# Performance work log

Hardware: AMD Instinct MI355X
Metric: run time of the kernel (lower is better)

Reference implementation:

```python
import math
import jax
import jax.numpy as jnp
from jax import lax

D_MODEL = 1024
BATCH = 8
SEQ = 4096
DEPTH = 4

MEM_LEN = 256
MAX_POS_OFFSET = 4096

DN_HEADS = 4
DN_HEAD_DIM = 128
DN_KEY_DIM = DN_HEADS * DN_HEAD_DIM
DN_QKV_DIM = 3 * DN_KEY_DIM
DN_CONV = 4
DN_CHUNK = 64

SW_HEADS = 8
SW_HEAD_DIM = 64
SW_DIM = SW_HEADS * SW_HEAD_DIM
SW_BRANCHES = ((128, 1), (512, 4), (2048, 16))
SW_BLOCK = 128
ROPE_THETA = 10000.0

IN_SPLITS = (DN_QKV_DIM, DN_KEY_DIM, DN_HEADS, DN_HEADS, SW_DIM, SW_DIM, SW_DIM)
HYB_IN = sum(IN_SPLITS)
HYB_MIX = DN_KEY_DIM + SW_DIM

S5_GROUP = 16
S5_GROUPS = D_MODEL // S5_GROUP
S5_STATE = 64

X_HEADS = 4
X_HEAD_DIM = D_MODEL // X_HEADS

FFN_HIDDEN = -(-8 * D_MODEL // (3 * 256)) * 256

N_EVEN = (DEPTH + 1) // 2
N_ODD = DEPTH // 2
DEEPNORM_ALPHA = (2 * DEPTH) ** 0.25
DEEPNORM_BETA = (8 * DEPTH) ** -0.25
LN_EPS = 1e-5
RMS_EPS = 1e-6


def _split_points(sizes):
    pts, acc = [], 0
    for s in sizes[:-1]:
        acc += s
        pts.append(acc)
    return pts


def layer_norm(x, g, b):
    xf = x.astype(jnp.float32)
    mu = xf.mean(-1, keepdims=True)
    var = jnp.square(xf - mu).mean(-1, keepdims=True)
    return (xf - mu) * lax.rsqrt(var + LN_EPS) * g.astype(jnp.float32) + b.astype(jnp.float32)


def post_norm(h, sub, g, b):
    return layer_norm(DEEPNORM_ALPHA * h.astype(jnp.float32) + sub.astype(jnp.float32), g, b).astype(h.dtype)


def rms_norm(x, g):
    xf = x.astype(jnp.float32)
    return xf * lax.rsqrt(jnp.mean(xf * xf, -1, keepdims=True) + RMS_EPS) * g.astype(jnp.float32)


def l2_normalize(x):
    xf = x.astype(jnp.float32)
    return xf * lax.rsqrt(jnp.sum(xf * xf, -1, keepdims=True) + RMS_EPS)


def causal_depthwise_conv(x, w):
    k, c = w.shape
    return lax.conv_general_dilated(
        x, w.astype(x.dtype)[:, None, :], window_strides=(1,), padding=[(k - 1, 0)],
        dimension_numbers=('NWC', 'WIO', 'NWC'), feature_group_count=c)


def rope(x, pos):
    d = x.shape[-1]
    inv_freq = ROPE_THETA ** (-jnp.arange(0, d, 2, dtype=jnp.float32) / d)
    ang = pos.astype(jnp.float32)[..., None] * inv_freq
    cos, sin = jnp.cos(ang)[:, :, None, :], jnp.sin(ang)[:, :, None, :]
    xf = x.astype(jnp.float32)
    x1, x2 = xf[..., : d // 2], xf[..., d // 2:]
    return jnp.concatenate([x1 * cos - x2 * sin, x2 * cos + x1 * sin], -1).astype(x.dtype)


def gated_delta_rule(q, k, v, g, beta):
    bsz, s, h, dk = q.shape
    dv = v.shape[-1]
    c = DN_CHUNK
    n = s // c

    def chunk(t):
        return t.reshape(bsz, n, c, h, -1).transpose(0, 3, 1, 2, 4)

    q = chunk(q) * (dk ** -0.5)
    k = chunk(k)
    v = chunk(v)
    g = jnp.cumsum(chunk(g[..., None])[..., 0], axis=-1)
    beta = chunk(beta[..., None])[..., 0]
    causal = jnp.tril(jnp.ones((c, c), dtype=bool))
    strict = jnp.tril(jnp.ones((c, c), dtype=bool), -1)
    decay = jnp.exp(jnp.where(causal, g[..., :, None] - g[..., None, :], -jnp.inf))
    k_beta = k * beta[..., None]
    lower = jnp.where(strict, jnp.einsum('bhnid,bhnjd->bhnij', k_beta, k), 0.0) * decay
    eye = jnp.eye(c, dtype=jnp.float32)
    rhs = jnp.concatenate([v * beta[..., None], k_beta * jnp.exp(g)[..., None]], axis=-1)
    sol = lax.linalg.triangular_solve(lower + eye, rhs, left_side=True, lower=True,
                                      unit_diagonal=True)
    u, w = sol[..., :dv], sol[..., dv:]
    intra = jnp.einsum('bhnid,bhnjd->bhnij', q, k) * decay
    q_dec = q * jnp.exp(g)[..., None]
    g_last = g[..., -1]
    k_dec = k * jnp.exp(g_last[..., None] - g)[..., None]

    def step(state, inp):
        q_c, w_c, u_c, k_c, a_c, gl = inp
        v_new = u_c - jnp.einsum('bhcd,bhde->bhce', w_c, state)
        out = (jnp.einsum('bhcd,bhde->bhce', q_c, state)
               + jnp.einsum('bhij,bhje->bhie', a_c, v_new))
        state = state * jnp.exp(gl)[..., None, None] + jnp.einsum('bhcd,bhce->bhde', k_c, v_new)
        return state, out

    xs = tuple(jnp.moveaxis(t, 2, 0) for t in (q_dec, w, u, k_dec, intra, g_last))
    state0 = jnp.zeros((bsz, h, dk, dv), jnp.float32)
    _, out = lax.scan(step, state0, xs)
    return out.transpose(1, 0, 3, 2, 4).reshape(bsz, s, h, dv)


def gated_deltanet(qkv, z, b_logit, a_logit, conv_w, a_log, dt_bias, norm_g):
    bsz, s, _ = qkv.shape
    qkv = jax.nn.silu(causal_depthwise_conv(qkv, conv_w))
    q, k, v = jnp.split(qkv, [DN_KEY_DIM, 2 * DN_KEY_DIM], axis=-1)
    heads = lambda t: t.reshape(bsz, s, DN_HEADS, DN_HEAD_DIM)
    q = l2_normalize(heads(q))
    k = l2_normalize(heads(k))
    v = heads(v).astype(jnp.float32)
    beta = jax.nn.sigmoid(b_logit.astype(jnp.float32))
    g = -jnp.exp(a_log.astype(jnp.float32)) * jax.nn.softplus(
        a_logit.astype(jnp.float32) + dt_bias.astype(jnp.float32))
    o = gated_delta_rule(q, k, v, g, beta)
    o = rms_norm(o, norm_g) * jax.nn.silu(heads(z).astype(jnp.float32))
    return o.reshape(bsz, s, DN_KEY_DIM)


def dilated_branch(q, k, v, window, dilation):
    bsz, s, h, d = q.shape
    steps = window // dilation
    span = dilation * SW_BLOCK
    s_pad = -(-s // span) * span
    length = s_pad // dilation
    nb = length // SW_BLOCK

    def to_blocks(t):
        t = jnp.pad(t, ((0, 0), (0, s_pad - s), (0, 0), (0, 0)))
        t = t.reshape(bsz, length, dilation, h, -1).transpose(0, 2, 1, 3, 4)
        return t.reshape(bsz, dilation, nb, SW_BLOCK, h, -1)

    def with_prev(t):
        prev = jnp.pad(t, ((0, 0), (0, 0), (1, 0), (0, 0), (0, 0), (0, 0)))[:, :, :-1]
        return jnp.concatenate([prev, t], axis=3)

    def from_blocks(t):
        t = t.reshape(bsz, dilation, length, h, -1).transpose(0, 2, 1, 3, 4)
        return t.reshape(bsz, s_pad, h, -1)[:, :s]

    qb = to_blocks(q)
    kw = with_prev(to_blocks(k))
    vw = with_prev(to_blocks(v))
    scores = jnp.einsum('brnqhd,brnkhd->brnhqk', qb, kw,
                        preferred_element_type=jnp.float32) * (d ** -0.5)
    qi = jnp.arange(SW_BLOCK)[:, None] + SW_BLOCK
    kj = jnp.arange(2 * SW_BLOCK)[None, :]
    dist = qi - kj
    blk = jnp.arange(nb)[:, None, None]
    valid = (dist >= 0) & (dist <= steps) & (blk * SW_BLOCK + kj - SW_BLOCK >= 0)
    scores = jnp.where(valid[None, None, :, None], scores, -jnp.inf)
    m = scores.max(-1, keepdims=True)
    p = jnp.exp(scores - m)
    l = p.sum(-1)
    o = jnp.einsum('brnhqk,brnkhd->brnqhd', p, vw.astype(jnp.float32))
    o = o / jnp.swapaxes(l, -1, -2)[..., None]
    lse = jnp.swapaxes(m[..., 0] + jnp.log(l), -1, -2)
    return from_blocks(o), from_blocks(lse[..., None])[..., 0]


def dilated_attention(q, k, v, pos):
    q = rope(q, pos)
    k = rope(k, pos)
    outs, lses = [], []
    for window, dilation in SW_BRANCHES:
        o, lse = dilated_branch(q, k, v, window, dilation)
        outs.append(o)
        lses.append(lse)
    wts = jax.nn.softmax(jnp.stack(lses), axis=0)[..., None]
    return jnp.sum(jnp.stack(outs) * wts, axis=0)


def delta_dilated_mixer(h, positions, w_in, conv_w, a_log, dt_bias, norm_g, w_out):
    bsz, s, _ = h.shape
    proj = h @ w_in
    dn_qkv, dn_z, dn_b, dn_a, sw_q, sw_k, sw_v = jnp.split(proj, _split_points(IN_SPLITS), axis=-1)
    a_out = gated_deltanet(dn_qkv, dn_z, dn_b, dn_a, conv_w, a_log, dt_bias, norm_g)
    heads = lambda t: t.reshape(bsz, s, SW_HEADS, SW_HEAD_DIM)
    b_out = dilated_attention(heads(sw_q), heads(sw_k), heads(sw_v), positions).reshape(bsz, s, SW_DIM)
    mixed = jnp.concatenate([a_out, b_out], axis=-1).astype(h.dtype)
    return mixed @ w_out


def _lin_rec_combine(e1, e2):
    a1, b1 = e1
    a2, b2 = e2
    return a1 * a2, a2 * b1 + b2


def s5_mixer(u, a_re, a_im, log_dt, b_re, b_im, c_re, c_im, d_skip, w_o, w_g):
    bsz, s, d = u.shape
    uf = u.astype(jnp.float32)
    ug = uf.reshape(bsz, s, S5_GROUPS, S5_GROUP)
    f32 = jnp.float32
    a = lax.complex(a_re.astype(f32), a_im.astype(f32))
    dt = jnp.exp(log_dt.astype(f32))[:, None]
    a_bar = jnp.exp(a * dt)
    b_bar = ((a_bar - 1.0) / a)[..., None] * lax.complex(b_re.astype(f32), b_im.astype(f32))
    bu = jnp.einsum('gph,bsgh->bsgp', b_bar, ug.astype(jnp.complex64))
    a_seq = jnp.broadcast_to(a_bar, (1, s) + a_bar.shape)
    _, states = lax.associative_scan(_lin_rec_combine, (a_seq, bu), axis=1)
    y = (jnp.einsum('ghp,bsgp->bsgh', c_re.astype(f32), states.real)
         - jnp.einsum('ghp,bsgp->bsgh', c_im.astype(f32), states.imag))
    y = y.reshape(bsz, s, d) + d_skip.astype(f32) * uf
    hid = jax.nn.gelu(y).astype(u.dtype)
    return (hid @ w_o) * jax.nn.sigmoid(hid @ w_g)


def memory_cross_attention(h, mem, wq, wk, wv, wo):
    bsz, s, _ = h.shape
    m = mem.shape[1]
    q = (h @ wq).reshape(bsz, s, X_HEADS, X_HEAD_DIM)
    k = (mem @ wk).reshape(bsz, m, X_HEADS, X_HEAD_DIM)
    v = (mem @ wv).reshape(bsz, m, X_HEADS, X_HEAD_DIM)
    scores = jnp.einsum('bqhd,bkhd->bhqk', q, k, preferred_element_type=jnp.float32) * (X_HEAD_DIM ** -0.5)
    p = jax.nn.softmax(scores, axis=-1)
    o = jnp.einsum('bhqk,bkhd->bqhd', p, v.astype(jnp.float32)).reshape(bsz, s, D_MODEL)
    return o.astype(h.dtype) @ wo


def swiglu(h, wg, wu, wd):
    return (jax.nn.silu(h @ wg) * (h @ wu)) @ wd


def setup_inputs(seed: int = 0) -> dict:
    key = jax.random.key(seed)
    keys = iter(jax.random.split(key, 48))
    f32 = jnp.float32

    def nrm(shape, scale):
        return jax.random.normal(next(keys), shape, f32) * scale

    def uni(shape, lo, hi):
        return jax.random.uniform(next(keys), shape, f32, lo, hi)

    def gain(shape):
        return 1.0 + nrm(shape, 0.02)
# ... rest of the reference not shown
```

## Files before the change

### kernel.hip

```cpp
#include <hip/hip_runtime.h>
#include <hip/hip_cooperative_groups.h>
#include <cstdio>
namespace cg = cooperative_groups;
#ifndef USE_XATTN_MFMA
#define USE_XATTN_MFMA 1
#endif
#ifndef USE_S5_GEMM
#define USE_S5_GEMM 1
#endif
#ifndef USE_DIL_MFMA
#define USE_DIL_MFMA 1
#endif

typedef unsigned short bf16_t;
using bf16x8 = __attribute__((ext_vector_type(8))) short;
using f32x4 = __attribute__((ext_vector_type(4))) float;
#define DI __device__ __forceinline__

constexpr int T_ = 32768, S_ = 4096;
constexpr size_t MiB = (size_t)1 << 20;
constexpr size_t SZ_SQ = (size_t)1024 * 1024, SZ_WIN = (size_t)3712 * 1024, SZ_GLU = (size_t)2048 * 1024,
                 SZ_GU = (size_t)5632 * 1024, SZ_WD = (size_t)1024 * 2816;
constexpr size_t SZ_COMMON = 4 * SZ_SQ + SZ_GU + SZ_WD;
constexpr size_t W_EVEN0 = 4 * SZ_COMMON;
// ... 156 lines not shown
  for (int i = 0; i < 4; ++i) { ra0[i] = aload(m0 + lrow + 32 * i, 0, lkc); rb0[i] = bload(n0 + lrow + 32 * i, 0, lkc); }
#pragma unroll
  for (int i = 0; i < 4; ++i) { ra1[i] = aload(m0 + lrow + 32 * i, 1, lkc); rb1[i] = bload(n0 + lrow + 32 * i, 1, lkc); }
#pragma unroll
  for (int i = 0; i < 4; ++i) {
    *(uint4*)(As + (lrow + 32 * i) * LDT + lkc) = ra0[i];
    *(uint4*)(Bs + (lrow + 32 * i) * LDT + lkc) = rb0[i];
  }
  __syncthreads();
  auto compute = [&](int cur) {
    const bf16_t* Ab = As + cur * 128 * LDT; const bf16_t* Bb = Bs + cur * 128 * LDT;
#pragma unroll
    for (int kk = 0; kk < 2; ++kk) {
      bf16x8 a[4], b[4];
#pragma unroll
      for (int mt = 0; mt < 4; ++mt) a[mt] = *(const bf16x8*)(Ab + (wm * 64 + mt * 16 + l15) * LDT + kk * 32 + quad * 8);
#pragma unroll
      for (int nt = 0; nt < 4; ++nt) b[nt] = *(const bf16x8*)(Bb + (wn * 64 + nt * 16 + l15) * LDT + kk * 32 + quad * 8);
#pragma unroll
      for (int mt = 0; mt < 4; ++mt)
#pragma unroll
        for (int nt = 0; nt < 4; ++nt) acc[mt][nt] = __builtin_amdgcn_mfma_f32_16x16x32_bf16(b[nt], a[mt], acc[mt][nt], 0, 0, 0);
    }
  };
  for (int ks = 0; ks < nks; ks += 2) {
    if (ks + 2 < nks) {
#pragma unroll
      for (int i = 0; i < 4; ++i) { ra0[i] = aload(m0 + lrow + 32 * i, ks + 2, lkc); rb0[i] = bload(n0 + lrow + 32 * i, ks + 2, lkc); }
    }
    compute(0);
#pragma unroll
    for (int i = 0; i < 4; ++i) {
      *(uint4*)(As + 128 * LDT + (lrow + 32 * i) * LDT + lkc) = ra1[i];
      *(uint4*)(Bs + 128 * LDT + (lrow + 32 * i) * LDT + lkc) = rb1[i];
    }
    __syncthreads();
    if (ks + 3 < nks) {
#pragma unroll
      for (int i = 0; i < 4; ++i) { ra1[i] = aload(m0 + lrow + 32 * i, ks + 3, lkc); rb1[i] = bload(n0 + lrow + 32 * i, ks + 3, lkc); }
    }
    compute(1);
    if (ks + 2 < nks) {
#pragma unroll
      for (int i = 0; i < 4; ++i) {
        *(uint4*)(As + (lrow + 32 * i) * LDT + lkc) = ra0[i];
        *(uint4*)(Bs + (lrow + 32 * i) * LDT + lkc) = rb0[i];
      }
    }
    __syncthreads();
  }
  epi(acc, m0 + wm * 64, n0 + wn * 64);
}

template <class F>
DI void for_tiles(int mtiles, int ntiles, F f) {
  const int xcd = BID() & 7, slot = BID() >> 3, nslot = GDIM() >> 3;
  const int per = (mtiles >> 3) * ntiles;
  for (int w = slot; w < per; w += nslot) {
    int mi = w / ntiles, ni = w - mi * ntiles;
    f((mi * 8 + xcd), ni);
  }
}

#define EPI_LOOP for (int mt = 0; mt < 4; ++mt) for (int nt = 0; nt < 4; ++nt) for (int r = 0; r < 4; ++r)

DI void epi_resid(const Params& p, f32x4 (&acc)[4][4], int rb, int cb) {
  const int lane = TID() & 63, l15 = lane & 15, quad = lane >> 4;
#pragma unroll
  for (int mt = 0; mt < 4; ++mt)
#pragma unroll
    for (int nt = 0; nt < 4; ++nt) {
      float4* ptr = (float4*)(p.out + (size_t)(rb + mt * 16 + l15) * 1024 + cb + nt * 16 + quad * 4);
      float4 h = *ptr;
      h.x = ALPHA * h.x + acc[mt][nt][0]; h.y = ALPHA * h.y + acc[mt][nt][1]; h.z = ALPHA * h.z + acc[mt][nt][2]; h.w = ALPHA * h.w + acc[mt][nt][3];
      *ptr = h;
    }
}
DI void epi_bf16(bf16_t* dst, int ld, f32x4 (&acc)[4][4], int rb, int cb) {
  const int lane = TID() & 63, l15 = lane & 15, quad = lane >> 4;
#pragma unroll
  for (int mt = 0; mt < 4; ++mt)
#pragma unroll
    for (int nt = 0; nt < 4; ++nt) {
      u32x2 v; v[0] = pack2(acc[mt][nt][0], acc[mt][nt][1]); v[1] = pack2(acc[mt][nt][2], acc[mt][nt][3]);
      *(u32x2*)(dst + (size_t)(rb + mt * 16 + l15) * ld + cb + nt * 16 + quad * 4) = v;
    }
}

struct PlainLoad {
  const bf16_t* base; int ld;
  DI uint4 operator()(int row, int ks, int kc) const { return *(const uint4*)((const char*)base + (unsigned)((row * ld + ks * 64 + kc) * 2)); }
};

DI void phase_proj(const Params& p, int i, bf16_t* smem) {
  const bf16_t* W = (const bf16_t*)(p.ws + OFF_W) + W_EVEN0 + (size_t)i * (SZ_WIN + SZ_SQ);
  PlainLoad al{(const bf16_t*)(p.ws + OFF_HB), 1024}, bl{W, 1024};
  bf16_t* dnqkv = (bf16_t*)(p.ws + OFF_DNQKV); bf16_t* z = (bf16_t*)(p.ws + OFF_Z);
  bf16_t* swq = (bf16_t*)(p.ws + OFF_SWQ); bf16_t* swk = (bf16_t*)(p.ws + OFF_SWK); bf16_t* swv = (bf16_t*)(p.ws + OFF_SWV);
  float* logit = (float*)(p.ws + OFF_LOGIT);
  const float* rc = (const float*)(p.ws + OFF_ROPE); const float* rs = rc + (size_t)T_ * 32;
  for_tiles(256, 29, [&](int mi, int ni) {
    gemm_tile(mi * 128, ni * 128, 16, al, bl, [&](f32x4 (&acc)[4][4], int rb, int cb) {
      const int lane = TID() & 63, l15 = lane & 15, quad = lane >> 4;
      if (cb < 1536) epi_bf16(dnqkv, 1536, acc, rb, cb);
      else if (cb < 2048) epi_bf16(z, 512, acc, rb, cb - 1536);
      else if (cb < 3072) {
        bf16_t* dst = (cb < 2560) ? swq : swk; const int c0 = (cb < 2560) ? cb - 2048 : cb - 2560;
#pragma unroll
        for (int mt = 0; mt < 4; ++mt) {
          const int row = rb + mt * 16 + l15;
#pragma unroll
          for (int nt = 0; nt < 2; ++nt) {
            const int d = nt * 16 + quad * 4;
            const float4 c = *(const float4*)(rc + (size_t)row * 32 + d), sn = *(const float4*)(rs + (size_t)row * 32 + d);
            const f32x4 x1 = acc[mt][nt], x2 = acc[mt][nt + 2];
            u32x2 o1, o2;
            o1[0] = pack2(x1[0] * c.x - x2[0] * sn.x, x1[1] * c.y - x2[1] * sn.y); o1[1] = pack2(x1[2] * c.z - x2[2] * sn.z, x1[3] * c.w - x2[3] * sn.w);
            o2[0] = pack2(x2[0] * c.x + x1[0] * sn.x, x2[1] * c.y + x1[1] * sn.y); o2[1] = pack2(x2[2] * c.z + x1[2] * sn.z, x2[3] * c.w + x1[3] * sn.w);
            *(u32x2*)(dst + (size_t)row * 512 + c0 + d) = o1;
            *(u32x2*)(dst + (size_t)row * 512 + c0 + d + 32) = o2;
          }
        }
      } else if (cb < 3584) epi_bf16(swv, 512, acc, rb, cb - 3072);
      else if (cb == 3584) {
        if (quad < 2) {
#pragma unroll
          for (int mt = 0; mt < 4; ++mt)
            *(float4*)(logit + (size_t)(rb + mt * 16 + l15) * 8 + quad * 4) = make_float4(acc[mt][0][0], acc[mt][0][1], acc[mt][0][2], acc[mt][0][3]);
        }
      }
    }, smem);
  });
}

DI void phase_dil_attn(const Params& p, int first, int nblk);

DI void phase_dn_prep(const Params& p, int i, char* smem) {
  bf16_t* qs = (bf16_t*)smem; bf16_t* ks = qs + 64 * 136; bf16_t* vs = ks + 64 * 136;
  float* Lm = (float*)(smem + 3 * 17408); float* beta = Lm + 64 * 68; float* gcum = beta + 64; float* egc = gcum + 64;
  const bf16_t* dnqkv = (const bf16_t*)(p.ws + OFF_DNQKV);
  const float* logit = (const float*)(p.ws + OFF_LOGIT);
  bf16_t* qd_g = (bf16_t*)(p.ws + OFF_QD); bf16_t* kd_g = (bf16_t*)(p.ws + OFF_KD); bf16_t* in_g = (bf16_t*)(p.ws + OFF_INTRA);
  bf16_t* w_g = (bf16_t*)(p.ws + OFF_WB); bf16_t* u_g = (bf16_t*)(p.ws + OFF_UB); float* eg_g = (float*)(p.ws + OFF_EG);
  const float* cw = p.dn_conv_w + (size_t)i * 4 * 1536;
  const int tid = TID(), wave = tid >> 6, lane = tid & 63, l15 = lane & 15, quad = lane >> 4;
  const float QS = 0.08838834764831845f;
  for (int item = BID(); item < 2048; item += GDIM()) {
    const int b = item >> 8, h = (item >> 6) & 3, n = item & 63;
    const int t0 = b * 4096 + n * 64, s0 = n * 64;
    const float A = __expf(p.dn_a_log[i * 4 + h]), dtb = p.dn_dt_bias[i * 4 + h];
    {
      float cw0[3][4], cw1[3][4], x0[3][4], x1[3][4];
#pragma unroll
      for (int which = 0; which < 3; ++which)
#pragma unroll
        for (int j = 0; j < 4; ++j) {
          const int col = which * 512 + h * 128 + lane * 2;
          cw0[which][j] = cw[j * 1536 + col]; cw1[which][j] = cw[j * 1536 + col + 1];
        }
      const int ilb = wave * 16;
#pragma unroll
      for (int which = 0; which < 3; ++which)
#pragma unroll
        for (int j = 0; j < 3; ++j) {
          const int sq = s0 + ilb - 3 + j;
          unsigned v = 0u;
          if (sq >= 0) v = *(const unsigned*)(dnqkv + (size_t)(t0 + ilb - 3 + j) * 1536 + which * 512 + h * 128 + lane * 2);
          x0[which][j + 1] = bf2f((bf16_t)(v & 0xffff)); x1[which][j + 1] = bf2f((bf16_t)(v >> 16));
        }
#pragma unroll 4
      for (int tt = 0; tt < 16; ++tt) {
        const int il = ilb + tt;
#pragma unroll
        for (int which = 0; which < 3; ++which) {
          x0[which][0] = x0[which][1]; x0[which][1] = x0[which][2]; x0[which][2] = x0[which][3];
          x1[which][0] = x1[which][1]; x1[which][1] = x1[which][2]; x1[which][2] = x1[which][3];
          const unsigned v = *(const unsigned*)(dnqkv + (size_t)(t0 + il) * 1536 + which * 512 + h * 128 + lane * 2);
          x0[which][3] = bf2f((bf16_t)(v & 0xffff)); x1[which][3] = bf2f((bf16_t)(v >> 16));
          float y0 = cw0[which][0] * x0[which][0] + cw0[which][1] * x0[which][1] + cw0[which][2] * x0[which][2] + cw0[which][3] * x0[which][3];
          float y1 = cw1[which][0] * x1[which][0] + cw1[which][1] * x1[which][1] + cw1[which][2] * x1[which][2] + cw1[which][3] * x1[which][3];
          y0 = siluf_(y0); y1 = siluf_(y1);
          if (which < 2) {
            float ss = wave_sum(y0 * y0 + y1 * y1);
            float sc = rsqrtf(ss + 1e-6f);
            y0 *= sc; y1 *= sc;
// ... 141 lines not shown
    }
#pragma unroll
    for (int mt = 0; mt < 8; ++mt) {
      f32x4 a = S[mt];
      a[0] *= eg; a[1] *= eg; a[2] *= eg; a[3] *= eg;
#pragma unroll
      for (int s = 0; s < 2; ++s) a = MFMA16(*(const bf16x8*)(kl + (mt * 16 + l15) * 72 + s * 32 + quad * 8), vb[s], a);
      S[mt] = a;
    }
    __syncthreads();
    if (n + 1 < 64) CH_LSTORE();
    __syncthreads();
  }
}

DI void phase_mix(const Params& p, int i, bf16_t* smem) {
  if (BID() < 64) { dn_chain_item(p, BID(), smem); return; }
  phase_dil_attn(p, BID() - 64, GDIM() - 64);
}

DI void phase_dn_post(const Params& p, int i) {
  const bf16_t* ob = (const bf16_t*)(p.ws + OFF_UB);
  bf16_t* z = (bf16_t*)(p.ws + OFF_Z);
  const float* ng = p.dn_norm_g + i * 128;
  const int wave = TID() >> 6, lane = TID() & 63;
  const int N = T_ * 4;
  for (int base = BID() * 4; base < N; base += GDIM() * 4) {
    const int item = base + wave;
    const int t = item >> 2, h = item & 3, b = t >> 12, sidx = t & 4095;
    const size_t g = (size_t)item * 128 + lane * 2;
    const size_t og = ((size_t)((b * 4 + h) * 64 + (sidx >> 6))) * 8192 + (sidx & 63) * 128 + lane * 2;
    unsigned ov = *(const unsigned*)(ob + og), zv = *(const unsigned*)(z + g);
    float o0 = bf2f((bf16_t)(ov & 0xffff)), o1 = bf2f((bf16_t)(ov >> 16));
    float z0 = bf2f((bf16_t)(zv & 0xffff)), z1 = bf2f((bf16_t)(zv >> 16));
    float ms = wave_sum(o0 * o0 + o1 * o1) * (1.f / 128.f);
    float rr = rsqrtf(ms + 1e-6f);
    float r0 = o0 * rr * ng[lane * 2] * siluf_(z0), r1 = o1 * rr * ng[lane * 2 + 1] * siluf_(z1);
    *(unsigned*)(z + g) = pack2(r0, r1);
  }
}

struct MixLoad {
  const bf16_t* a; const bf16_t* b;
  DI uint4 operator()(int row, int ks, int kc) const {
    const unsigned off = (unsigned)((row * 512 + (ks & 7) * 64 + kc) * 2);
    return *(const uint4*)((const char*)((ks < 8) ? a : b) + off);
  }
};

DI void phase_wout(const Params& p, int i, bf16_t* smem) {
  const bf16_t* W = (const bf16_t*)(p.ws + OFF_W) + W_EVEN0 + (size_t)i * (SZ_WIN + SZ_SQ) + SZ_WIN;
  MixLoad al{(const bf16_t*)(p.ws + OFF_Z), (const bf16_t*)(p.ws + OFF_SWQ)};
  PlainLoad bl{W, 1024};
  for_tiles(256, 8, [&](int mi, int ni) {
    gemm_tile(mi * 128, ni * 128, 16, al, bl, [&](f32x4 (&acc)[4][4], int rb, int cb) { epi_resid(p, acc, rb, cb); }, smem);
  });
}

DI void phase_ln(const Params& p, const float* g, const float* b) {
  const int wave = TID() >> 6, lane = TID() & 63;
  bf16_t* hb = (bf16_t*)(p.ws + OFF_HB);
  for (int row = BID() * 4 + wave; row < T_; row += GDIM() * 4) {
    float4* y = (float4*)(p.out + (size_t)row * 1024);
    float4 v[4];
    float s = 0.f;
#pragma unroll
    for (int i = 0; i < 4; ++i) { v[i] = y[lane + 64 * i]; s += v[i].x + v[i].y + v[i].z + v[i].w; }
    const float mu = wave_sum(s) * (1.f / 1024.f);
    float q = 0.f;
#pragma unroll
    for (int i = 0; i < 4; ++i) { float a = v[i].x - mu, b2 = v[i].y - mu, c = v[i].z - mu, d = v[i].w - mu; q += a * a + b2 * b2 + c * c + d * d; }
    const float rstd = rsqrtf(wave_sum(q) * (1.f / 1024.f) + 1e-5f);
#pragma unroll
    for (int i = 0; i < 4; ++i) {
      float4 gg = ((const float4*)g)[lane + 64 * i], bb = ((const float4*)b)[lane + 64 * i];
      float4 o;
      o.x = (v[i].x - mu) * rstd * gg.x + bb.x; o.y = (v[i].y - mu) * rstd * gg.y + bb.y;
      o.z = (v[i].z - mu) * rstd * gg.z + bb.z; o.w = (v[i].w - mu) * rstd * gg.w + bb.w;
      y[lane + 64 * i] = o;
      uint2 ob; ob.x = pack2(o.x, o.y); ob.y = pack2(o.z, o.w);
      ((uint2*)(hb + (size_t)row * 1024))[lane + 64 * i] = ob;
    }
  }
}

DI void phase_s5_naive(const Params& p, int i) {
  const int wave = TID() >> 6, lane = TID() & 63;
  bf16_t* hid = (bf16_t*)(p.ws + OFF_HID);
  for (int base = BID() * 4; base < 512; base += GDIM() * 4) {
    const int item = base + wave, b = item >> 6, g = item & 63;
    const int gp = (i * 64 + g) * 64 + lane;
    const double dt = exp((double)p.s5_log_dt[i * 64 + g]);
    const double are = p.s5_a_re[gp], aim = p.s5_a_im[gp];
    const double lr = are * dt, li = aim * dt;
    const double kk = rint(li * 0.15915494309189535);
    const double red = li - kk * 6.283185307179586;
    const double e = exp(lr);
    const double abr = e * cos(red), abi = e * sin(red);
    const double den = are * are + aim * aim;
    const double nr = abr - 1.0, ni = abi;
    const double cfr = (nr * are + ni * aim) / den, cfi = (ni * are - nr * aim) / den;
    float bbr[16], bbi[16], cr[16], ci[16];
#pragma unroll
    for (int h = 0; h < 16; ++h) {
      const double br = p.s5_b_re[(size_t)gp * 16 + h], bi = p.s5_b_im[(size_t)gp * 16 + h];
      bbr[h] = (float)(cfr * br - cfi * bi); bbi[h] = (float)(cfr * bi + cfi * br);
      cr[h] = p.s5_c_re[((size_t)(i * 64 + g) * 16 + h) * 64 + lane];
      ci[h] = p.s5_c_im[((size_t)(i * 64 + g) * 16 + h) * 64 + lane];
    }
// ... 118 lines not shown
        const float er = endbuf[pp * 129 + n], ei = endbuf[(64 + pp) * 129 + n];
        const float nr = a.x * sr - a.y * si + er, ni = a.x * si + a.y * sr + ei;
        sr = nr; si = ni;
      }
    }
    __syncthreads();
  }
}

DI void phase_s5_y(const Params& p, int i, bf16_t* smem) {
  const bf16_t* Ktab = (const bf16_t*)(p.ws + OFF_KTAB); const bf16_t* Gtab = (const bf16_t*)(p.ws + OFF_GTAB);
  const bf16_t* hb = (const bf16_t*)(p.ws + OFF_HB); const bf16_t* sin_ = (const bf16_t*)(p.ws + OFF_SIN);
  bf16_t* hid = (bf16_t*)(p.ws + OFF_HID);
  for (int w = BID(); w < 2048; w += GDIM()) {
    const int g = w >> 5, mtile = (w >> 3) & 3, b = w & 7;
    const int nT = mtile * 2 + 2;
    auto al = [=](int row, int ks, int kc) -> uint4 {
      if (ks < nT) {
        const int k = ks * 64 + kc, sidx = k >> 4, hi0 = k & 15, t = row >> 4, ho = row & 15;
        if (t >= sidx) return *(const uint4*)((const char*)Ktab + (unsigned)(((((g * 32 + (t - sidx)) * 16 + ho) * 16) + hi0) * 2));
        return make_uint4(0, 0, 0, 0);
      }
      return *(const uint4*)((const char*)Gtab + (unsigned)((((g * 512 + row) * 128) + (ks - nT) * 64 + kc) * 2));
    };
    auto bl = [=](int n, int ks, int kc) -> uint4 {
      if (ks < nT) {
        const int k = ks * 64 + kc, sidx = k >> 4, hi0 = k & 15;
        return *(const uint4*)((const char*)hb + (unsigned)(((b * 4096 + n * 32 + sidx) * 1024 + g * 16 + hi0) * 2));
      }
      return *(const uint4*)((const char*)sin_ + (unsigned)((((g * 1024 + b * 128 + n) * 128) + (ks - nT) * 64 + kc) * 2));
    };
    gemm_tile(0, mtile * 128, nT + 2, bl, al, [&](f32x4 (&acc)[4][4], int rb, int cb) {
      const int lane = TID() & 63, l15 = lane & 15, quad = lane >> 4;
      const float4 dsk = *(const float4*)(p.s5_d + i * 1024 + g * 16 + quad * 4);
#pragma unroll
      for (int mt = 0; mt < 4; ++mt)
#pragma unroll
        for (int nt = 0; nt < 4; ++nt) {
          const int t = (cb + nt * 16) >> 4, n = rb + mt * 16 + l15;
          const size_t tok = (size_t)b * 4096 + n * 32 + t;
          const float4 u = *(const float4*)(p.out + tok * 1024 + g * 16 + quad * 4);
          u32x2 v;
          v[0] = pack2(gelu_tanh(acc[mt][nt][0] + dsk.x * u.x), gelu_tanh(acc[mt][nt][1] + dsk.y * u.y));
          v[1] = pack2(gelu_tanh(acc[mt][nt][2] + dsk.z * u.z), gelu_tanh(acc[mt][nt][3] + dsk.w * u.w));
          *(u32x2*)(hid + tok * 1024 + g * 16 + quad * 4) = v;
        }
    }, smem);
  }
}

DI void phase_glu(const Params& p, int i, bf16_t* smem) {
  const bf16_t* W = (const bf16_t*)(p.ws + OFF_W) + W_ODD0 + (size_t)i * SZ_GLU;
  PlainLoad al{(const bf16_t*)(p.ws + OFF_HID), 1024}, bl{W, 1024};
  for_tiles(256, 16, [&](int mi, int ni) {
    gemm_tile(mi * 128, ni * 128, 16, al, bl, [&](f32x4 (&acc)[4][4], int rb, int cb) {
      const int lane = TID() & 63, l15 = lane & 15, quad = lane >> 4;
#pragma unroll
      for (int mt = 0; mt < 4; ++mt)
#pragma unroll
        for (int np = 0; np < 2; ++np) {
          float4* ptr = (float4*)(p.out + (size_t)(rb + mt * 16 + l15) * 1024 + (cb >> 1) + np * 16 + quad * 4);
          float4 h = *ptr;
          h.x = ALPHA * h.x + acc[mt][2 * np][0] * sigmoidf_(acc[mt][2 * np + 1][0]);
          h.y = ALPHA * h.y + acc[mt][2 * np][1] * sigmoidf_(acc[mt][2 * np + 1][1]);
          h.z = ALPHA * h.z + acc[mt][2 * np][2] * sigmoidf_(acc[mt][2 * np + 1][2]);
          h.w = ALPHA * h.w + acc[mt][2 * np][3] * sigmoidf_(acc[mt][2 * np + 1][3]);
          *ptr = h;
        }
    }, smem);
  });
}

DI void phase_xproj(const Params& p, int l, bf16_t* smem) {
  const bf16_t* wc = (const bf16_t*)(p.ws + OFF_W) + (size_t)l * SZ_COMMON;
  {
    PlainLoad al{(const bf16_t*)(p.ws + OFF_HB), 1024}, bl{wc, 1024};
    bf16_t* q = (bf16_t*)(p.ws + OFF_XQ);
    for_tiles(256, 8, [&](int mi, int ni) {
      gemm_tile(mi * 128, ni * 128, 16, al, bl, [&](f32x4 (&acc)[4][4], int rb, int cb) { epi_bf16(q, 1024, acc, rb, cb); }, smem);
    });
  }
  {
    const float* memf = p.mem;
    auto al = [=](int row, int ks, int kc) -> uint4 {
      const float4* src = (const float4*)((const char*)memf + (unsigned)((row * 1024 + ks * 64 + kc) * 4));
      float4 a = src[0], b2 = src[1];
      return make_uint4(pack2(a.x, a.y), pack2(a.z, a.w), pack2(b2.x, b2.y), pack2(b2.z, b2.w));
    };
    bf16_t* kx = (bf16_t*)(p.ws + OFF_KX); bf16_t* vx = (bf16_t*)(p.ws + OFF_VX);
    for_tiles(16, 16, [&](int mi, int ni) {
      const bool isv = ni >= 8;
      PlainLoad bl{isv ? (wc + 2 * SZ_SQ) : (wc + SZ_SQ), 1024};
      gemm_tile(mi * 128, (ni & 7) * 128, 16, al, bl, [&](f32x4 (&acc)[4][4], int rb, int cb) {
        if (!isv) { epi_bf16(kx, 1024, acc, rb, cb); return; }
        const int lane = TID() & 63, l15 = lane & 15, quad = lane >> 4;
#pragma unroll
        for (int mt = 0; mt < 4; ++mt)
#pragma unroll
          for (int nt = 0; nt < 4; ++nt) {
            const int row = rb + mt * 16 + l15, col = cb + nt * 16 + quad * 4;
            const int b = row >> 8, key = row & 255, h = col >> 8, d = col & 255;
            bf16_t* dst = vx + ((size_t)((b * 4 + h) * 256 + d)) * 256 + key;
#pragma unroll
            for (int r = 0; r < 4; ++r) dst[r * 256] = f2bf(acc[mt][nt][r]);
          }
      }, smem);
    });
  }
}


DI void phase_xattn(const Params& p) {
  const int wave = TID() >> 6, lane = TID() & 63, l15 = lane & 15, quad = lane >> 4;
  const bf16_t* q = (const bf16_t*)(p.ws + OFF_XQ); const bf16_t* kx = (const bf16_t*)(p.ws + OFF_KX); const bf16_t* vxT = (const bf16_t*)(p.ws + OFF_VX);
  bf16_t* xo = (bf16_t*)(p.ws + OFF_XO);
  for (int item = BID(); item < 2048; item += GDIM()) {
    const int b = item >> 8, h = (item >> 6) & 3, qb = item & 63;
    const size_t tq = (size_t)b * 4096 + qb * 64 + wave * 16 + l15;
    bf16x8 qf[8];
#pragma unroll
    for (int ks = 0; ks < 8; ++ks) qf[ks] = *(const bf16x8*)(q + tq * 1024 + h * 256 + ks * 32 + quad * 8);
    f32x4 s[16];
#pragma unroll
    for (int mt = 0; mt < 16; ++mt) {
      const bf16_t* kp = kx + (size_t)(b * 256 + mt * 16 + l15) * 1024 + h * 256 + quad * 8;
      f32x4 a = {0.f, 0.f, 0.f, 0.f};
#pragma unroll
      for (int ks = 0; ks < 8; ++ks) a = MFMA16(*(const bf16x8*)(kp + ks * 32), qf[ks], a);
      s[mt] = a;
      if (mt & 1) __builtin_amdgcn_sched_barrier(0);
    }
    float m = -1e30f;
#pragma unroll
// ... 80 lines not shown
    for (int j = 0; j < 8; ++j) {
      const int c = (2 * s2 + (j >> 2)) * 16 + quad * 4 + (j & 3);
      int kap = tok0 - W + R * c;
      kap = min(max(kap, 0), 4095);
      vv[j] = *(const u32x2*)(swv + (rowbase + kap) * 512 + h * 64 + 4 * l15);
    }
#pragma unroll
    for (int t4 = 0; t4 < 4; ++t4) {
      u32x4 t;
#pragma unroll
      for (int m = 0; m < 4; ++m) {
        const unsigned a = vv[2 * m][t4 >> 1], b2 = vv[2 * m + 1][t4 >> 1];
        t[m] = (t4 & 1) ? ((a >> 16) | (b2 & 0xffff0000u)) : ((a & 0xffffu) | (b2 << 16));
      }
      o[t4] = MFMA16(__builtin_bit_cast(bf16x8, t), pf, o[t4]);
    }
    __builtin_amdgcn_sched_barrier(0);
  }
}

DI void phase_dil_attn(const Params& p, int first, int nblk) {
  const int wave = TID() >> 6, lane = TID() & 63, l15 = lane & 15, quad = lane >> 4;
  bf16_t* swq = (bf16_t*)(p.ws + OFF_SWQ); const bf16_t* swk = (const bf16_t*)(p.ws + OFF_SWK); const bf16_t* swv = (const bf16_t*)(p.ws + OFF_SWV);
  for (int item = first; item < 4096; item += nblk) {
    const int b = item >> 9, h = (item >> 6) & 7, G = (item >> 2) & 15, sub = item & 3;
    const int tok0 = G * 256 + sub * 4 + wave;
    const size_t rowbase = (size_t)b * 4096;
    const size_t tq = rowbase + tok0 + 16 * l15;
    bf16x8 qf[2];
    qf[0] = *(const bf16x8*)(swq + tq * 512 + h * 64 + quad * 8);
    qf[1] = *(const bf16x8*)(swq + tq * 512 + h * 64 + 32 + quad * 8);
    float m = -1e30f, l = 0.f;
    f32x4 o[4];
#pragma unroll
    for (int dt = 0; dt < 4; ++dt) o[dt] = f32x4{0.f, 0.f, 0.f, 0.f};
    dil_branch<16, 9>(swk, swv, rowbase, h, tok0, qf, m, l, o, l15, quad);
    dil_branch<4, 12>(swk, swv, rowbase, h, tok0, qf, m, l, o, l15, quad);
    dil_branch<1, 24>(swk, swv, rowbase, h, tok0, qf, m, l, o, l15, quad);
    l += __shfl_xor(l, 16); l += __shfl_xor(l, 32);
    const float il = 1.f / l;
    u32x4 w0, w1;
    w0[0] = pack2(o[0][0] * il, o[1][0] * il); w0[1] = pack2(o[2][0] * il, o[3][0] * il);
    w0[2] = pack2(o[0][1] * il, o[1][1] * il); w0[3] = pack2(o[2][1] * il, o[3][1] * il);
    w1[0] = pack2(o[0][2] * il, o[1][2] * il); w1[1] = pack2(o[2][2] * il, o[3][2] * il);
    w1[2] = pack2(o[0][3] * il, o[1][3] * il); w1[3] = pack2(o[2][3] * il, o[3][3] * il);
    *(u32x4*)(swq + tq * 512 + h * 64 + quad * 16) = w0;
    *(u32x4*)(swq + tq * 512 + h * 64 + quad * 16 + 8) = w1;
  }
}

DI void phase_xo(const Params& p, int l, bf16_t* smem) {
  const bf16_t* wc = (const bf16_t*)(p.ws + OFF_W) + (size_t)l * SZ_COMMON + 3 * SZ_SQ;
  PlainLoad al{(const bf16_t*)(p.ws + OFF_XO), 1024}, bl{wc, 1024};
  for_tiles(256, 8, [&](int mi, int ni) {
    gemm_tile(mi * 128, ni * 128, 16, al, bl, [&](f32x4 (&acc)[4][4], int rb, int cb) { epi_resid(p, acc, rb, cb); }, smem);
  });
}

DI void phase_ffn_gu(const Params& p, int l, bf16_t* smem) {
  const bf16_t* W = (const bf16_t*)(p.ws + OFF_W) + (size_t)l * SZ_COMMON + 4 * SZ_SQ;
  PlainLoad al{(const bf16_t*)(p.ws + OFF_HB), 1024}, bl{W, 1024};
  bf16_t* act = (bf16_t*)(p.ws + OFF_ACT);
  for_tiles(256, 44, [&](int mi, int ni) {
    gemm_tile(mi * 128, ni * 128, 16, al, bl, [&](f32x4 (&acc)[4][4], int rb, int cb) {
      const int lane = TID() & 63, l15 = lane & 15, quad = lane >> 4;
#pragma unroll
      for (int mt = 0; mt < 4; ++mt)
#pragma unroll
        for (int np = 0; np < 2; ++np) {
          u32x2 v;
          v[0] = pack2(siluf_(acc[mt][2 * np][0]) * acc[mt][2 * np + 1][0], siluf_(acc[mt][2 * np][1]) * acc[mt][2 * np + 1][1]);
          v[1] = pack2(siluf_(acc[mt][2 * np][2]) * acc[mt][2 * np + 1][2], siluf_(acc[mt][2 * np][3]) * acc[mt][2 * np + 1][3]);
          *(u32x2*)(act + (size_t)(rb + mt * 16 + l15) * 2816 + (cb >> 1) + np * 16 + quad * 4) = v;
        }
    }, smem);
  });
}
DI void phase_ffn_down(const Params& p, int l, bf16_t* smem) {
  const bf16_t* W = (const bf16_t*)(p.ws + OFF_W) + (size_t)l * SZ_COMMON + 4 * SZ_SQ + SZ_GU;
  PlainLoad al{(const bf16_t*)(p.ws + OFF_ACT), 2816}, bl{W, 2816};
  for_tiles(256, 8, [&](int mi, int ni) {
    gemm_tile(mi * 128, ni * 128, 44, al, bl, [&](f32x4 (&acc)[4][4], int rb, int cb) { epi_resid(p, acc, rb, cb); }, smem);
  });
}


#define XB_TMO      128
#define XB_XCNT(j)  (256  + 64 * (j))
#define XB_XSUB(j)  (1280 + 64 * (j))
#define XB_XGEN(j)  (2304 + 64 * (j))
#define XB_TOP      3328
#define XB_TOPGEN   3392
#define XCD_BAR_WORDS 3456
#define XB_SPIN_CAP (1u << 22)
#define LAS __attribute__((address_space(3)))
DI unsigned xb_ld(unsigned* p) { return __hip_atomic_load(p, __ATOMIC_RELAXED, __HIP_MEMORY_SCOPE_AGENT); }
DI unsigned xb_add(unsigned* p, unsigned v) { return __hip_atomic_fetch_add(p, v, __ATOMIC_RELAXED, __HIP_MEMORY_SCOPE_AGENT); }
DI unsigned xb_xcc_id() { return (unsigned)__builtin_amdgcn_s_getreg((3 << 11) | 20) & 0xFu; }
#define XB_SPIN(cond, bar) do { unsigned _sp = 0; while (cond) { __builtin_amdgcn_s_sleep(1); \
    if ((++_sp & 255u) == 0u) { if (xb_ld(&(bar)[XB_TMO])) break; if (_sp > XB_SPIN_CAP) { atomicAdd(&(bar)[XB_TMO], 1u); break; } } } } while (0)
struct XcdBarrier { unsigned* bar; unsigned x; volatile LAS unsigned* st; };
DI XcdBarrier xcd_barrier_post(unsigned* bar, volatile LAS unsigned* st) {
  XcdBarrier b; b.bar = bar; b.x = xb_xcc_id(); b.st = st;
  if (threadIdx.x == 0) (void)xb_add(&bar[XB_XCNT(b.x)], 1u);
  return b;
}
DI void xcd_barrier_complete(unsigned* bar, unsigned x, unsigned& nloc, unsigned& nx) {
  const unsigned G = gridDim.x * gridDim.y * gridDim.z;
  unsigned sum, cnt, mine, sp = 0u;
  for (;;) {
    sum = 0u; cnt = 0u; mine = 0u;
#pragma unroll
    for (unsigned j = 0; j < 16; ++j) { const unsigned c = xb_ld(&bar[XB_XCNT(j)]); sum += c; cnt += (c > 0u) ? 1u : 0u; mine = (j == x) ? c : mine; }
    if (sum == G) break;
    __builtin_amdgcn_s_sleep(1);
    if ((++sp & 255u) == 0u) { if (xb_ld(&bar[XB_TMO])) break; if (sp > XB_SPIN_CAP) { atomicAdd(&bar[XB_TMO], 1u); break; } }
  }
  nloc = mine > 0u ? mine : 1u; nx = cnt > 0u ? cnt : 1u;
}
DI void xcd_barrier(const XcdBarrier& b) {
  asm volatile("s_waitcnt vmcnt(0)" ::: "memory");
  __syncthreads();
  if (threadIdx.x == 0) {
    unsigned* bar = b.bar;
    __builtin_amdgcn_s_waitcnt(0);
    unsigned nloc = b.st[0], nx = b.st[1];
    if (nloc == 0u) { xcd_barrier_complete(bar, b.x, nloc, nx); b.st[0] = nloc; b.st[1] = nx; }
    const unsigned old = xb_add(&bar[XB_XSUB(b.x)], 1u);
    const unsigned gen = old / nloc;
    if (old + 1u == (gen + 1u) * nloc) {
      __builtin_amdgcn_fence(__ATOMIC_RELEASE, "agent");
      asm volatile("s_waitcnt vmcnt(0)" ::: "memory");
      const unsigned og = xb_add(&bar[XB_TOP], 1u);
      const unsigned tg = og / nx;
      if (og + 1u == (tg + 1u) * nx) xb_add(&bar[XB_TOPGEN], 1u);
      else XB_SPIN(xb_ld(&bar[XB_TOPGEN]) == tg, bar);
// ... 76 lines not shown
```

Baseline: 10.46 ms.

## Stream GEMM tiles with cross-tile prefetch and grouped N-tile ordering

```diff
diff --git a/kernel.hip b/kernel.hip
--- a/kernel.hip
+++ b/kernel.hip
@@ -232,6 +232,99 @@
   epi(acc, m0 + wm * 64, n0 + wn * 64);
 }
 
+DI void tile_of(int w, int mtiles, int ntiles, int xcd, int& m0, int& n0) {
+  const int mper = mtiles >> 3, full = mper * 8;
+  int gidx = w / full;
+  const int ngroups = (ntiles + 7) >> 3;
+  if (gidx > ngroups - 1) gidx = ngroups - 1;
+  const int rest = w - gidx * full;
+  const int wg = min(8, ntiles - 8 * gidx);
+  const int ml = rest / wg, ni = 8 * gidx + (rest - ml * wg);
+  m0 = (ml * 8 + xcd) * 128; n0 = ni * 128;
+}
+template <class AL, class BL, class EP>
+DI void gemm_stream(int mtiles, int ntiles, int nks, AL aload, BL bload, EP epi, bf16_t* smem) {
+  const int xcd = BID() & 7, slot = BID() >> 3, nslot = GDIM() >> 3;
+  const int per = (mtiles >> 3) * ntiles;
+  if (slot >= per) return;
+  bf16_t* As = smem; bf16_t* Bs = smem + 2 * 128 * LDT;
+  const int tid = TID(), lane = tid & 63, wave = tid >> 6;
+  const int wm = wave >> 1, wc = wave & 1, l15 = lane & 15, quad = lane >> 4;
+  const int lrow = tid >> 3, lkc = (tid & 7) * 8;
+  f32x4 acc[4][4];
+  uint4 ra0[4], rb0[4], ra1[4], rb1[4];
+  int w = slot;
+  int m0, n0;
+  tile_of(w, mtiles, ntiles, xcd, m0, n0);
+#pragma unroll
+  for (int i = 0; i < 4; ++i) { ra0[i] = aload(m0 + lrow + 32 * i, 0, lkc); rb0[i] = bload(n0 + lrow + 32 * i, 0, lkc); }
+#pragma unroll
+  for (int i = 0; i < 4; ++i) { ra1[i] = aload(m0 + lrow + 32 * i, 1, lkc); rb1[i] = bload(n0 + lrow + 32 * i, 1, lkc); }
+#pragma unroll
+  for (int i = 0; i < 4; ++i) {
+    *(uint4*)(As + (lrow + 32 * i) * LDT + lkc) = ra0[i];
+    *(uint4*)(Bs + (lrow + 32 * i) * LDT + lkc) = rb0[i];
+  }
+  __syncthreads();
+  auto compute = [&](int cur) {
+    const bf16_t* Ab = As + cur * 128 * LDT; const bf16_t* Bb = Bs + cur * 128 * LDT;
+#pragma unroll
+    for (int kk = 0; kk < 2; ++kk) {
+      bf16x8 a[4], b[4];
+#pragma unroll
+      for (int mt = 0; mt < 4; ++mt) a[mt] = *(const bf16x8*)(Ab + (wm * 64 + mt * 16 + l15) * LDT + kk * 32 + quad * 8);
+#pragma unroll
+      for (int nt = 0; nt < 4; ++nt) b[nt] = *(const bf16x8*)(Bb + (wc * 64 + nt * 16 + l15) * LDT + kk * 32 + quad * 8);
+#pragma unroll
+      for (int mt = 0; mt < 4; ++mt)
+#pragma unroll
+        for (int nt = 0; nt < 4; ++nt) acc[mt][nt] = __builtin_amdgcn_mfma_f32_16x16x32_bf16(b[nt], a[mt], acc[mt][nt], 0, 0, 0);
+    }
+  };
+  for (;;) {
+    const int wnext = w + nslot;
+    const bool has_next = wnext < per;
+    int m1 = 0, n1 = 0;
+    if (has_next) tile_of(wnext, mtiles, ntiles, xcd, m1, n1);
+#pragma unroll
+    for (int i = 0; i < 4; ++i)
+#pragma unroll
+      for (int j = 0; j < 4; ++j) acc[i][j] = f32x4{0.f, 0.f, 0.f, 0.f};
+    for (int ks = 0; ks < nks; ks += 2) {
+      const bool in2 = ks + 2 < nks;
+      if (in2 || has_next) {
+        const int mm = in2 ? m0 : m1, nn = in2 ? n0 : n1, kq = in2 ? ks + 2 : 0;
+#pragma unroll
+        for (int i = 0; i < 4; ++i) { ra0[i] = aload(mm + lrow + 32 * i, kq, lkc); rb0[i] = bload(nn + lrow + 32 * i, kq, lkc); }
+      }
+      compute(0);
+#pragma unroll
+      for (int i = 0; i < 4; ++i) {
+        *(uint4*)(As + 128 * LDT + (lrow + 32 * i) * LDT + lkc) = ra1[i];
+        *(uint4*)(Bs + 128 * LDT + (lrow + 32 * i) * LDT + lkc) = rb1[i];
+      }
+      __syncthreads();
+      if (in2 || has_next) {
+        const int mm = in2 ? m0 : m1, nn = in2 ? n0 : n1, kq = in2 ? ks + 3 : 1;
+#pragma unroll
+        for (int i = 0; i < 4; ++i) { ra1[i] = aload(mm + lrow + 32 * i, kq, lkc); rb1[i] = bload(nn + lrow + 32 * i, kq, lkc); }
+      }
+      compute(1);
+      if (in2 || has_next) {
+#pragma unroll
+        for (int i = 0; i < 4; ++i) {
+          *(uint4*)(As + (lrow + 32 * i) * LDT + lkc) = ra0[i];
+          *(uint4*)(Bs + (lrow + 32 * i) * LDT + lkc) = rb0[i];
+        }
+      }
+      __syncthreads();
+    }
+    epi(acc, m0 + wm * 64, n0 + wc * 64);
+    if (!has_next) break;
+    w = wnext; m0 = m1; n0 = n1;
+  }
+}
+
 template <class F>
 DI void for_tiles(int mtiles, int ntiles, F f) {
   const int xcd = BID() & 7, slot = BID() >> 3, nslot = GDIM() >> 3;
@@ -279,8 +372,8 @@
   bf16_t* swq = (bf16_t*)(p.ws + OFF_SWQ); bf16_t* swk = (bf16_t*)(p.ws + OFF_SWK); bf16_t* swv = (bf16_t*)(p.ws + OFF_SWV);
   float* logit = (float*)(p.ws + OFF_LOGIT);
   const float* rc = (const float*)(p.ws + OFF_ROPE); const float* rs = rc + (size_t)T_ * 32;
-  for_tiles(256, 29, [&](int mi, int ni) {
-    gemm_tile(mi * 128, ni * 128, 16, al, bl, [&](f32x4 (&acc)[4][4], int rb, int cb) {
+  {
+    gemm_stream(256, 29, 16, al, bl, [&](f32x4 (&acc)[4][4], int rb, int cb) {
       const int lane = TID() & 63, l15 = lane & 15, quad = lane >> 4;
       if (cb < 1536) epi_bf16(dnqkv, 1536, acc, rb, cb);
       else if (cb < 2048) epi_bf16(z, 512, acc, rb, cb - 1536);
@@ -310,7 +403,7 @@
         }
       }
     }, smem);
-  });
+  }
 }
 
 DI void phase_dil_attn(const Params& p, int first, int nblk);
@@ -558,9 +651,9 @@
   const bf16_t* W = (const bf16_t*)(p.ws + OFF_W) + W_EVEN0 + (size_t)i * (SZ_WIN + SZ_SQ) + SZ_WIN;
   MixLoad al{(const bf16_t*)(p.ws + OFF_Z), (const bf16_t*)(p.ws + OFF_SWQ)};
   PlainLoad bl{W, 1024};
-  for_tiles(256, 8, [&](int mi, int ni) {
-    gemm_tile(mi * 128, ni * 128, 16, al, bl, [&](f32x4 (&acc)[4][4], int rb, int cb) { epi_resid(p, acc, rb, cb); }, smem);
-  });
+  {
+    gemm_stream(256, 8, 16, al, bl, [&](f32x4 (&acc)[4][4], int rb, int cb) { epi_resid(p, acc, rb, cb); }, smem);
+  }
 }
 
 DI void phase_ln(const Params& p, const float* g, const float* b) {
@@ -785,8 +878,8 @@
 DI void phase_glu(const Params& p, int i, bf16_t* smem) {
   const bf16_t* W = (const bf16_t*)(p.ws + OFF_W) + W_ODD0 + (size_t)i * SZ_GLU;
   PlainLoad al{(const bf16_t*)(p.ws + OFF_HID), 1024}, bl{W, 1024};
-  for_tiles(256, 16, [&](int mi, int ni) {
-    gemm_tile(mi * 128, ni * 128, 16, al, bl, [&](f32x4 (&acc)[4][4], int rb, int cb) {
+  {
+    gemm_stream(256, 16, 16, al, bl, [&](f32x4 (&acc)[4][4], int rb, int cb) {
       const int lane = TID() & 63, l15 = lane & 15, quad = lane >> 4;
 #pragma unroll
       for (int mt = 0; mt < 4; ++mt)
@@ -801,7 +894,7 @@
           *ptr = h;
         }
     }, smem);
-  });
+  }
 }
 
 DI void phase_xproj(const Params& p, int l, bf16_t* smem) {
@@ -809,9 +902,7 @@
   {
     PlainLoad al{(const bf16_t*)(p.ws + OFF_HB), 1024}, bl{wc, 1024};
     bf16_t* q = (bf16_t*)(p.ws + OFF_XQ);
-    for_tiles(256, 8, [&](int mi, int ni) {
-      gemm_tile(mi * 128, ni * 128, 16, al, bl, [&](f32x4 (&acc)[4][4], int rb, int cb) { epi_bf16(q, 1024, acc, rb, cb); }, smem);
-    });
+    gemm_stream(256, 8, 16, al, bl, [&](f32x4 (&acc)[4][4], int rb, int cb) { epi_bf16(q, 1024, acc, rb, cb); }, smem);
   }
   {
     const float* memf = p.mem;
@@ -998,17 +1089,17 @@
 DI void phase_xo(const Params& p, int l, bf16_t* smem) {
   const bf16_t* wc = (const bf16_t*)(p.ws + OFF_W) + (size_t)l * SZ_COMMON + 3 * SZ_SQ;
   PlainLoad al{(const bf16_t*)(p.ws + OFF_XO), 1024}, bl{wc, 1024};
-  for_tiles(256, 8, [&](int mi, int ni) {
-    gemm_tile(mi * 128, ni * 128, 16, al, bl, [&](f32x4 (&acc)[4][4], int rb, int cb) { epi_resid(p, acc, rb, cb); }, smem);
-  });
+  {
+    gemm_stream(256, 8, 16, al, bl, [&](f32x4 (&acc)[4][4], int rb, int cb) { epi_resid(p, acc, rb, cb); }, smem);
+  }
 }
 
 DI void phase_ffn_gu(const Params& p, int l, bf16_t* smem) {
   const bf16_t* W = (const bf16_t*)(p.ws + OFF_W) + (size_t)l * SZ_COMMON + 4 * SZ_SQ;
   PlainLoad al{(const bf16_t*)(p.ws + OFF_HB), 1024}, bl{W, 1024};
   bf16_t* act = (bf16_t*)(p.ws + OFF_ACT);
-  for_tiles(256, 44, [&](int mi, int ni) {
-    gemm_tile(mi * 128, ni * 128, 16, al, bl, [&](f32x4 (&acc)[4][4], int rb, int cb) {
+  {
+    gemm_stream(256, 44, 16, al, bl, [&](f32x4 (&acc)[4][4], int rb, int cb) {
       const int lane = TID() & 63, l15 = lane & 15, quad = lane >> 4;
 #pragma unroll
       for (int mt = 0; mt < 4; ++mt)
@@ -1020,14 +1111,14 @@
           *(u32x2*)(act + (size_t)(rb + mt * 16 + l15) * 2816 + (cb >> 1) + np * 16 + quad * 4) = v;
         }
     }, smem);
-  });
+  }
 }
 DI void phase_ffn_down(const Params& p, int l, bf16_t* smem) {
   const bf16_t* W = (const bf16_t*)(p.ws + OFF_W) + (size_t)l * SZ_COMMON + 4 * SZ_SQ + SZ_GU;
   PlainLoad al{(const bf16_t*)(p.ws + OFF_ACT), 2816}, bl{W, 2816};
-  for_tiles(256, 8, [&](int mi, int ni) {
-    gemm_tile(mi * 128, ni * 128, 44, al, bl, [&](f32x4 (&acc)[4][4], int rb, int cb) { epi_resid(p, acc, rb, cb); }, smem);
-  });
+  {
+    gemm_stream(256, 8, 44, al, bl, [&](f32x4 (&acc)[4][4], int rb, int cb) { epi_resid(p, acc, rb, cb); }, smem);
+  }
 }
 
 
```

Result: no change. 10.34 ms (-1.2%).
